# Kernel optimization log

Measured on AMD Instinct MI355X. Metric: run time of the kernel, lower is better.

## Reference

```python
import jax
import jax.numpy as jnp
from jax import lax

D_MODEL = 1024
BATCH = 32
SEQ = 256
DEPTH = 4
DEC_BATCH = 8
DEC_SEQ = 4096
PAST_LEN = 512

GRID_W = 64
HEAD_DIM = 64
A_HEADS = 8
A_KV_HEADS = 2
A_GROUPS = A_HEADS // A_KV_HEADS
A_WIDTH = A_HEADS * HEAD_DIM
B_HEADS = 8
B_NOPE = 64
B_ROPE = 32
B_VDIM = 64
B_KV_RANK = 128
B_WIDTH = B_HEADS * B_VDIM
C_HEADS = 8
C_WIDTH = C_HEADS * HEAD_DIM
C_DECAY_LORA = 64
C_AAA_LORA = 64
C_SHIFT_DIM = 3 * C_WIDTH + 2 * C_DECAY_LORA + 2 * C_AAA_LORA
N_BRANCHES = 3
IN_SPLITS = (A_WIDTH, A_KV_HEADS * HEAD_DIM, A_KV_HEADS * HEAD_DIM, A_WIDTH,
             B_HEADS * (B_NOPE + B_ROPE), B_KV_RANK, B_ROPE, B_WIDTH,
             C_SHIFT_DIM, C_WIDTH, N_BRANCHES * D_MODEL)
IN_DIM = sum(IN_SPLITS)
Q_BLOCK = 128
ROPE_THETA = 10000.0
NORM_EPS = 1e-6
C_GN_EPS = 64e-5


def _rmsnorm(x, w):
    xf = x.astype(jnp.float32)
    y = xf * lax.rsqrt(jnp.mean(xf * xf, axis=-1, keepdims=True) + NORM_EPS)
    return (y * w.astype(jnp.float32)).astype(x.dtype)


def _split_in(u):
    idx = []
    acc = 0
    for s in IN_SPLITS[:-1]:
        acc += s
        idx.append(acc)
    return jnp.split(u, idx, axis=-1)


def _modulation(cond, w, b):
    m = jax.nn.silu(cond) @ w + b
    return jnp.split(m, 3, axis=-1)


def _grid_positions(n_tokens):
    rows = n_tokens // GRID_W
    row = jnp.repeat(jnp.arange(rows, dtype=jnp.int32), GRID_W)
    col = jnp.tile(jnp.arange(GRID_W, dtype=jnp.int32), rows)
    return row, col


def _rope_1d(x, pos):
    half = x.shape[-1] // 2
    inv = ROPE_THETA ** (-jnp.arange(half, dtype=jnp.float32) / half)
    ang = pos.astype(jnp.float32)[:, None] * inv[None, :]
    cos = jnp.cos(ang)[:, None, :]
    sin = jnp.sin(ang)[:, None, :]
    xf = x.astype(jnp.float32)
    x1, x2 = xf[..., :half], xf[..., half:]
    out = jnp.concatenate([x1 * cos - x2 * sin, x2 * cos + x1 * sin], axis=-1)
    return out.astype(x.dtype)


def _rope_2d(x, row, col):
    half = x.shape[-1] // 2
    return jnp.concatenate([_rope_1d(x[..., :half], row), _rope_1d(x[..., half:], col)], axis=-1)


def _block_attention(q, k, v):
    bsz, sq = q.shape[0], q.shape[1]
    n_blocks = sq // Q_BLOCK
    scale = q.shape[-1] ** -0.5
    qb = jnp.swapaxes(q.reshape((bsz, n_blocks, Q_BLOCK) + q.shape[2:]), 0, 1)

    def one_block(q_blk):
        s = jnp.einsum('bqkgd,bskd->bkgqs', q_blk, k, preferred_element_type=jnp.float32) * scale
        p = jax.nn.softmax(s, axis=-1)
        return jnp.einsum('bkgqs,bskd->bqkgd', p.astype(v.dtype), v)

    o = lax.map(one_block, qb)
    return jnp.swapaxes(o, 0, 1).reshape(bsz, sq, -1)


def _shift_centered(s, mu_prev, mu_next):
    prev = jnp.pad(s[:, :-1], ((0, 0), (1, 0), (0, 0)))
    nxt = jnp.pad(s[:, 1:], ((0, 0), (0, 1), (0, 0)))
    return s + mu_prev * (prev - s) + mu_next * (nxt - s)


def _wkv_scan(s0, r, w, k, v, a_vec, b_vec, reverse):
    xs = tuple(jnp.moveaxis(t, 1, 0) for t in (r, w, k, v, a_vec, b_vec))

    def step(state, inp):
        r_t, w_t, k_t, v_t, a_t, b_t = inp
        sa = jnp.einsum('bhij,bhj->bhi', state, a_t)
        state = (state * w_t[:, :, None, :] + sa[..., None] * b_t[:, :, None, :]
                 + v_t[..., None] * k_t[:, :, None, :])
        y_t = jnp.einsum('bhij,bhj->bhi', state, r_t)
        return state, y_t

    s_fin, ys = lax.scan(step, s0, xs, reverse=reverse)
    return s_fin, jnp.moveaxis(ys, 0, 1)


def _branch_c(c_in, s0_f, s0_b, lp):
    f32 = jnp.float32
    bsz, t = c_in.shape[:2]
    x = _shift_centered(c_in, lp['c_mu_prev'], lp['c_mu_next']).astype(f32)
    wdt = C_WIDTH
    r = x[..., :wdt]
    k = x[..., wdt:2 * wdt]
    v = x[..., 2 * wdt:3 * wdt]
    wd = x[..., 3 * wdt:3 * wdt + 2 * C_DECAY_LORA].reshape(bsz, t, 2, C_DECAY_LORA)
    ad = x[..., 3 * wdt + 2 * C_DECAY_LORA:].reshape(bsz, t, 2, C_AAA_LORA)

    def hd(z):
        return z.reshape(bsz, t, C_HEADS, HEAD_DIM)

    w0 = lp['c_w0'].astype(f32)
    w_up = lp['c_w_up'].astype(f32)
    a0 = lp['c_a0'].astype(f32)
    a_up = lp['c_a_up'].astype(f32)
    k_a = lp['c_k_a'].astype(f32)
    r_k = lp['c_r_k'].astype(f32)
    rh, vh = hd(r), hd(v)
    kk = hd(k * lp['c_k_k'].astype(f32))
    kk = kk / jnp.maximum(jnp.sqrt(jnp.sum(kk * kk, axis=-1, keepdims=True)), 1e-12)
    ys, bonuses, finals = [], [], []
    for d, s0 in ((0, s0_f), (1, s0_b)):
        w_raw = w0[d] + jnp.tanh(wd[:, :, d]) @ w_up[d]
        decay = jnp.exp(-jnp.exp(-jax.nn.softplus(-w_raw) - 0.5))
        a = jax.nn.sigmoid(a0[d] + ad[:, :, d] @ a_up[d])
        k_d = hd(k * (1.0 + (a - 1.0) * k_a))
        s_fin, y_d = _wkv_scan(s0.astype(f32), rh, hd(decay), k_d, vh, -kk, kk * hd(a), reverse=(d == 1))
        ys.append(y_d)
        bonuses.append(jnp.sum(rh * k_d * r_k, axis=-1, keepdims=True) * vh)
        finals.append(s_fin)
    y = ys[0] + ys[1]
    mu = jnp.mean(y, axis=-1, keepdims=True)
    var = jnp.mean(jnp.square(y - mu), axis=-1, keepdims=True)
    yn = ((y - mu) * lax.rsqrt(var + C_GN_EPS)).reshape(bsz, t, wdt)
    yn = yn * lp['c_lnx_w'].astype(f32) + lp['c_lnx_b'].astype(f32)
    yn = yn + (bonuses[0] + bonuses[1]).reshape(bsz, t, wdt)
    return yn, finals[0], finals[1]


def _a_qkv(a_q, a_k, a_v, lp):
    bsz, t = a_q.shape[:2]
    q = _rmsnorm(a_q.reshape(bsz, t, A_HEADS, HEAD_DIM), lp['a_qnorm_w'])
    k = _rmsnorm(a_k.reshape(bsz, t, A_KV_HEADS, HEAD_DIM), lp['a_knorm_w'])
    v = a_v.reshape(bsz, t, A_KV_HEADS, HEAD_DIM)
    return q, k, v


def _mla_attend(q, ckv_all, kr_all, lp):
    bsz, s = ckv_all.shape[:2]
    k_nope = (ckv_all @ lp['b_w_uk']).reshape(bsz, s, B_HEADS, B_NOPE)
    k_rope = jnp.broadcast_to(kr_all[:, :, None, :], (bsz, s, B_HEADS, B_ROPE))
    k = jnp.concatenate([k_nope, k_rope], axis=-1)
    v = (ckv_all @ lp['b_w_uv']).reshape(bsz, s, B_HEADS, B_VDIM)
    return _block_attention(q[:, :, :, None, :], k, v)


def _merge(gates, ya, yb, yc, lp):
    ga, gb, gc = jnp.split(jax.nn.sigmoid(gates), 3, axis=-1)
    mixed = ga * (ya @ lp['w_oa']) + gb * (yb @ lp['w_ob']) + gc * (yc @ lp['w_oc'])
    return mixed @ lp['w_out']


def _context_mixer(h, lp):
    bsz, t = h.shape[:2]
    a_q, a_k, a_v, a_z, b_q, b_ckv, b_kr, b_z, c_in, c_z, gates = _split_in(h @ lp['w_in'])
    q, k, v = _a_qkv(a_q, a_k, a_v, lp)
    ya = _block_attention(q.reshape(bsz, t, A_KV_HEADS, A_GROUPS, HEAD_DIM), k, v) * jax.nn.silu(a_z)
    qb = b_q.reshape(bsz, t, B_HEADS, B_NOPE + B_ROPE)
    ckv = _rmsnorm(b_ckv, lp['b_kvnorm_w'])
    yb = _mla_attend(qb, ckv, b_kr, lp) * jax.nn.silu(b_z)
    s0 = jnp.zeros((bsz, C_HEADS, HEAD_DIM, HEAD_DIM), jnp.float32)
    yc, s_f, s_b = _branch_c(c_in, s0, s0, lp)
    yc = yc.astype(h.dtype) * jax.nn.silu(c_z)
    return _merge(gates, ya, yb, yc, lp), k, v, ckv, b_kr, s_f, s_b


def _latent_mixer(h, lp, row, col, ctx_k, ctx_v, ctx_ckv, ctx_kr, s0_f, s0_b):
    bsz, t = h.shape[:2]
    a_q, a_k, a_v, a_z, b_q, b_ckv, b_kr, b_z, c_in, c_z, gates = _split_in(h @ lp['w_in'])
    q, k, v = _a_qkv(a_q, a_k, a_v, lp)
    q = _rope_2d(q, row, col)
    k = _rope_2d(k, row, col)
    k_all = jnp.concatenate([k, ctx_k.astype(k.dtype)], axis=1)
    v_all = jnp.concatenate([v, ctx_v.astype(v.dtype)], axis=1)
    ya = _block_attention(q.reshape(bsz, t, A_KV_HEADS, A_GROUPS, HEAD_DIM), k_all, v_all) * jax.nn.silu(a_z)
    qb = b_q.reshape(bsz, t, B_HEADS, B_NOPE + B_ROPE)
    qb = jnp.concatenate([qb[..., :B_NOPE], _rope_2d(qb[..., B_NOPE:], row, col)], axis=-1)
    kr = _rope_2d(b_kr[:, :, None, :], row, col)[:, :, 0, :]
    ckv = _rmsnorm(b_ckv, lp['b_kvnorm_w'])
    ckv_all = jnp.concatenate([ckv, ctx_ckv.astype(ckv.dtype)], axis=1)
    kr_all = jnp.concatenate([kr, ctx_kr.astype(kr.dtype)], axis=1)
    yb = _mla_attend(qb, ckv_all, kr_all, lp) * jax.nn.silu(b_z)
    yc, _, _ = _branch_c(c_in, s0_f, s0_b, lp)
    yc = yc.astype(h.dtype) * jax.nn.silu(c_z)
    return _merge(gates, ya, yb, yc, lp)


def setup_inputs(seed: int = 0) -> dict:
    key = jax.random.key(seed)
    keys = list(jax.random.split(key, 48))

    def nrm(shape, scale):
        return jax.random.normal(keys.pop(), shape, jnp.float32) * scale

    def uni(shape, lo, hi):
        return jax.random.uniform(keys.pop(), shape, jnp.float32, lo, hi)

    D = D_MODEL
    return {
        'x_prompt': nrm((BATCH, SEQ, D), 1.0),
        'x_sample': nrm((DEC_BATCH, DEC_SEQ, D), 1.0),
        'cache_a_k': nrm((DEC_BATCH, DEPTH, PAST_LEN, A_KV_HEADS, HEAD_DIM), 1.0),
        'cache_a_v': nrm((DEC_BATCH, DEPTH, PAST_LEN, A_KV_HEADS, HEAD_DIM), 1.0),
        'cache_b_ckv': nrm((DEC_BATCH, DEPTH, PAST_LEN, B_KV_RANK), 1.0),
        'cache_b_krope': nrm((DEC_BATCH, DEPTH, PAST_LEN, B_ROPE), 1.0),
        'state_c_fwd': nrm((DEC_BATCH, DEPTH, C_HEADS, HEAD_DIM, HEAD_DIM), 1.0),
        'state_c_bwd': nrm((DEC_BATCH, DEPTH, C_HEADS, HEAD_DIM, HEAD_DIM), 1.0),
        'c': nrm((DEC_BATCH, D), 1.0),
        'c_ctx': nrm((D,), 1.0),
        'norm_w': 1.0 + nrm((DEPTH, D), 0.1),
        'w_mod': nrm((DEPTH, D, 3 * D), 0.5 * D ** -0.5),
        'b_mod': nrm((DEPTH, 3 * D), 0.02),
        'w_in': nrm((DEPTH, D, IN_DIM), D ** -0.5),
        'a_qnorm_w': 1.0 + nrm((DEPTH, HEAD_DIM), 0.1),
        'a_knorm_w': 1.0 + nrm((DEPTH, HEAD_DIM), 0.1),
        'b_kvnorm_w': 1.0 + nrm((DEPTH, B_KV_RANK), 0.1),
        'b_w_uk': nrm((DEPTH, B_KV_RANK, B_HEADS * B_NOPE), B_KV_RANK ** -0.5),
# ... rest of the reference not shown
```

## Files before the change

kernel.hip:

```cpp
#define ONE_LAUNCH 1
#include <hip/hip_runtime.h>
#include <hip/hip_cooperative_groups.h>
#include <stdint.h>
#include <stdio.h>
namespace cg = cooperative_groups;

typedef unsigned short bf16_t;
typedef short bf16x8 __attribute__((ext_vector_type(8)));
typedef float f32x16 __attribute__((ext_vector_type(16)));
typedef float f32x4 __attribute__((ext_vector_type(4)));
typedef float f32x2 __attribute__((ext_vector_type(2)));
typedef unsigned u32x4 __attribute__((ext_vector_type(4)));
typedef unsigned u32x2 __attribute__((ext_vector_type(2)));
#define DI __device__ __forceinline__
#define MFMA32(a, b, c) __builtin_amdgcn_mfma_f32_32x32x16_bf16((a), (b), (c), 0, 0, 0)

constexpr int NT = 40960;
constexpr int NCTX = 8192;
constexpr int NK = 45056;
constexpr int ULD = 3488;
constexpr int MODLD = 3072;
constexpr int SMEM_BYTES = 78848;

constexpr size_t OFF_WIN = 0;
// ... 352 lines not shown
      const u32x2 w = *(const u32x2*)qr;
      float v[4] = {lo16(w.x), hi16(w.x), lo16(w.y), hi16(w.y)}, pv[4];
#pragma unroll
      for (int i = 0; i < 4; ++i) pv[i] = shx<2>(v[i]);
      if (lat) {
        const int pos = ((lane & 7) >> 2) ? pcol : prow;
        const bool lower = (lane & 2) == 0;
        const float* cs = cs8 + (pos * 8 + (lane & 1) * 4) * 2;
#pragma unroll
        for (int i = 0; i < 4; ++i) { const float c = cs[i * 2], s = cs[i * 2 + 1]; v[i] = lower ? v[i] * c - pv[i] * s : v[i] * c + pv[i] * s; }
      }
      u32x2 o; o.x = pack2(v[0] * sc, v[1] * sc); o.y = pack2(v[2] * sc, v[3] * sc);
      *(u32x2*)qr = o; }
  }
  {
    const unsigned w = *(const unsigned*)(u + 1536 + lane * 2);
    float a = lo16(w), b = hi16(w);
    float ss = a * a + b * b;
ss = wave_sum(ss);
    const float rs = rsqrtf(ss * (1.0f / 128.0f) + 1e-6f);
    const float* nw = p.in[I_KVNW] + l * 128 + lane * 2;
    a = a * rs * nw[0]; b = b * rs * nw[1];
    bf16_t* CKVN = (bf16_t*)(p.ws + OFF_R2);
    *(unsigned*)(CKVN + (size_t)krow * 128 + lane * 2) = pack2(a, b);
    if (!lat) { float* o = p.out + OUT_CKV + ((size_t)(seq * 4 + l) * 256 + t) * 128 + lane * 2; *(f32x2*)o = (f32x2){a, b}; }
  }
  {
    float v = bf2f(u[1664 + (lane & 31)]);
    const float pv = shx<8>(v);
    if (!lat) { if (lane < 32) p.out[OUT_KR + ((size_t)(seq * 4 + l) * 256 + t) * 32 + lane] = v; }
    else {
      const int d = lane & 31; const int pos = (d >> 4) ? pcol : prow; const bool lower = (d & 8) == 0;
      const float* cs = cs8 + (pos * 8 + (d & 7)) * 2;
      v = lower ? v * cs[0] - pv * cs[1] : v * cs[0] + pv * cs[1];
    }
    if (lane < 32) ((bf16_t*)(p.ws + OFF_KRB))[(size_t)krow * 32 + lane] = f2bf(v);
  }
}
DI void post_cached_row(const Params& p, int l, int idx, int lane) {
  const int b = idx >> 9, j = idx & 511;
  const int kr0 = NCTX + b * 4608, krow = kr0 + 4096 + j;
  const size_t cb = ((size_t)(b * 4 + l) * 512 + j);
  bf16_t* KA = (bf16_t*)(p.ws + OFF_KA); bf16_t* VAT = (bf16_t*)(p.ws + OFF_VAT); bf16_t* CKVN = (bf16_t*)(p.ws + OFF_R2); bf16_t* KRB = (bf16_t*)(p.ws + OFF_KRB);
  { const f32x2 v = *(const f32x2*)(p.in[I_CAK] + cb * 128 + lane * 2); *(unsigned*)(KA + (size_t)krow * 128 + lane * 2) = pack2(v.x, v.y); }
  { const f32x2 v = *(const f32x2*)(p.in[I_CAV] + cb * 128 + lane * 2);
    bf16_t* vt = VAT + (size_t)128 * kr0 + (size_t)(lane * 2) * 4608 + perm16(4096 + j);
    vt[0] = f2bf(v.x); vt[4608] = f2bf(v.y); }
  { const f32x2 v = *(const f32x2*)(p.in[I_CCKV] + cb * 128 + lane * 2); *(unsigned*)(CKVN + (size_t)krow * 128 + lane * 2) = pack2(v.x, v.y); }
  if (lane < 32) KRB[(size_t)krow * 32 + lane] = f2bf(p.in[I_CKR][cb * 32 + lane]);
}
DI void phase_post(const Params& p, int l) {
  const int lane = otid() & 63, wid = __builtin_amdgcn_readfirstlane(otid() >> 6);
  for (int item = blockIdx.x; item < NT / 4 + 1024; item += gridDim.x) {
    if (item < NT / 4) post_row(p, l, item * 4 + wid, lane);
    else post_cached_row(p, l, (item - NT / 4) * 4 + wid, lane);
  }
}

DI void phase_upproj(const Params& p, char* smem) {
  const bf16_t* A = (const bf16_t*)(p.ws + OFF_R2);
  const bf16_t* W = (const bf16_t*)(p.ws + OFF_WU);
  bf16_t* KN = (bf16_t*)(p.ws + OFF_KN); bf16_t* VBT = (bf16_t*)(p.ws + OFF_VBT);
  const int ntiles = 352 * 8;
  for (int tile = blockIdx.x; tile < ntiles; tile += gridDim.x) {
    const int mt = tile >> 3, nt = tile & 7, m0 = mt * 128, n0 = nt * 128;
    f32x16 acc[2][2]; zero_acc<2>(acc);
    gemm_mainloop<2>(acc, A + (size_t)m0 * 128, 128, 64, W + (size_t)n0 * 128, 128, 128, smem);
    const int lane = otid() & 63, wid = __builtin_amdgcn_readfirstlane(otid() >> 6), wm = wid >> 1, wn = wid & 1, r = lane & 31, hh = lane >> 5;
    int seq, t0;
    if (m0 < NCTX) { seq = m0 >> 8; t0 = m0 & 255; } else { const int rr = m0 - NCTX; seq = 32 + rr / 4608; t0 = rr % 4608; }
#pragma unroll
    for (int j = 0; j < 2; ++j) {
      const int col = n0 + wn * 64 + j * 32 + r;
      if (n0 < 512) {
#pragma unroll
        for (int i = 0; i < 2; ++i) {
          bf16_t* kp = KN + (size_t)(m0 + wm * 64 + i * 32) * 512;
          const int lo = 4 * hh * 512 + col;
#pragma unroll
          for (int e = 0; e < 16; ++e) (kp + crowu(e) * 512)[lo] = f2bf(acc[i][j][e]);
        }
      } else {
        const int Tk = seq_tk(seq);
        bf16_t* vt = VBT + (size_t)512 * keyrow0(seq) + (size_t)(col - 512) * Tk;
#pragma unroll
        for (int i = 0; i < 2; ++i) {
          const int tt = t0 + wm * 64 + i * 32;
#pragma unroll
          for (int g2 = 0; g2 < 2; ++g2) {
            float v[8];
#pragma unroll
            for (int e = 0; e < 8; ++e) v[e] = acc[i][j][g2 * 8 + e];
            *(u32x4*)(vt + tt + 16 * g2 + 8 * hh) = pack8(v);
          }
        }
      }
    }
  }
}

template <int DQK>
DI void attn_item(const bf16_t* Qw, int q_ld, const bf16_t* K1, int k1_ld, const bf16_t* K2, int k2_ld,
                  const bf16_t* Vt, int vt_ld, int nkeys, bf16_t* Ow, int o_ld, char* smem) {
  constexpr int KS = DQK * 2 + 16;
  constexpr int KBYTES = 64 * KS;
  constexpr int VS = 144;
  constexpr int VBYTES = 64 * VS;
  constexpr int STAGE = KBYTES + VBYTES;
  constexpr int CPR = DQK / 8;
  constexpr int NKC = 64 * CPR / 256;
  constexpr int NS = DQK / 16;
  const int tid = otid(), lane = tid & 63, r = lane & 31, hh = lane >> 5;
  bf16x8 qf[NS];
#pragma unroll
  for (int s = 0; s < NS; ++s) qf[s] = *(const bf16x8*)(Qw + (size_t)r * q_ld + 16 * s + 8 * hh);
  f32x16 o[2];
#pragma unroll
  for (int n = 0; n < 2; ++n)
#pragma unroll
    for (int e = 0; e < 16; ++e) o[n][e] = 0.f;
  float m_run = -1e30f, lsum = 0.f;
  u32x4 rk[NKC], rv[2];
  int krow_[NKC], kc_[NKC];
#pragma unroll
  for (int q = 0; q < NKC; ++q) { const int id = q * 256 + tid; krow_[q] = id / CPR; kc_[q] = id % CPR; }
  const int vrow = tid >> 3, vc = tid & 7;
  auto gload = [&](int key0) {
#pragma unroll
    for (int q = 0; q < NKC; ++q) {
      const bf16_t* src = (DQK == 64 || kc_[q] < 8) ? K1 + (size_t)(key0 + krow_[q]) * k1_ld + kc_[q] * 8 : K2 + (size_t)(key0 + krow_[q]) * k2_ld + (kc_[q] - 8) * 8;
      rk[q] = *(const u32x4*)src;
    }
#pragma unroll
    for (int q = 0; q < 2; ++q) rv[q] = *(const u32x4*)(Vt + (size_t)(vrow + 32 * q) * vt_ld + key0 + vc * 8);
  };
  auto lstore = [&](int buf) {
    char* base = smem + buf * STAGE;
#pragma unroll
    for (int q = 0; q < NKC; ++q) *(u32x4*)(base + krow_[q] * KS + kc_[q] * 16) = rk[q];
#pragma unroll
    for (int q = 0; q < 2; ++q) *(u32x4*)(base + KBYTES + (vrow + 32 * q) * VS + vc * 16) = rv[q];
  };
  const int ntl = nkeys >> 6;
  gload(0); lstore(0);
  if (ntl > 1) gload(64);
  __syncthreads();
  for (int tl = 0; tl < ntl; ++tl) {
    const char* base = smem + (tl & 1) * STAGE;
    bf16x8 kf[2][NS], vf[2][2][2];
#pragma unroll
    for (int kb = 0; kb < 2; ++kb)
#pragma unroll
      for (int ks = 0; ks < NS; ++ks) kf[kb][ks] = *(const bf16x8*)(base + (kb * 32 + r) * KS + (2 * ks + hh) * 16);
    f32x16 s[2];
#pragma unroll
    for (int kb = 0; kb < 2; ++kb)
#pragma unroll
      for (int e = 0; e < 16; ++e) s[kb][e] = 0.f;
#pragma unroll
    for (int ks = 0; ks < NS; ++ks)
#pragma unroll
      for (int kb = 0; kb < 2; ++kb) s[kb] = MFMA32(kf[kb][ks], qf[ks], s[kb]);
#pragma unroll
    for (int kb = 0; kb < 2; ++kb)
#pragma unroll
      for (int s2 = 0; s2 < 2; ++s2)
#pragma unroll
        for (int n = 0; n < 2; ++n) vf[kb][s2][n] = *(const bf16x8*)(base + KBYTES + (32 * n + r) * VS + (kb * 32 + 16 * s2 + 8 * hh) * 2);
    float mx = s[0][0];
#pragma unroll
    for (int kb = 0; kb < 2; ++kb)
#pragma unroll
      for (int e = 0; e < 16; ++e) mx = fmaxf(mx, s[kb][e]);
    { const unsigned u = __float_as_uint(mx); auto sw = __builtin_amdgcn_permlane32_swap(u, u, false, false); mx = fmaxf(__uint_as_float(sw[0]), __uint_as_float(sw[1])); }
    const float m_new = fmaxf(m_run, mx);
    const float alpha = __builtin_amdgcn_exp2f(m_run - m_new);
    m_run = m_new;
    float ps = 0.f;
#pragma unroll
    for (int kb = 0; kb < 2; ++kb)
#pragma unroll
      for (int e = 0; e < 16; ++e) { const float pe = __builtin_amdgcn_exp2f(s[kb][e] - m_new); s[kb][e] = pe; ps += pe; }
    lsum = lsum * alpha + ps;
#pragma unroll
    for (int n = 0; n < 2; ++n)
#pragma unroll
      for (int e = 0; e < 16; ++e) o[n][e] *= alpha;
#pragma unroll
    for (int kb = 0; kb < 2; ++kb)
#pragma unroll
      for (int s2 = 0; s2 < 2; ++s2) {
        u32x4 pw;
        pw.x = pack2(s[kb][8 * s2 + 0], s[kb][8 * s2 + 1]); pw.y = pack2(s[kb][8 * s2 + 2], s[kb][8 * s2 + 3]);
        pw.z = pack2(s[kb][8 * s2 + 4], s[kb][8 * s2 + 5]); pw.w = pack2(s[kb][8 * s2 + 6], s[kb][8 * s2 + 7]);
        const bf16x8 pf = __builtin_bit_cast(bf16x8, pw);
#pragma unroll
        for (int n = 0; n < 2; ++n) o[n] = MFMA32(vf[kb][s2][n], pf, o[n]);
      }
    if (tl + 1 < ntl) { lstore((tl + 1) & 1); if (tl + 2 < ntl) gload((tl + 2) * 64); }
    __syncthreads();
  }
  lsum = xsum32(lsum);
  const float inv = 1.0f / lsum;
#pragma unroll
  for (int n = 0; n < 2; ++n)
#pragma unroll
    for (int g = 0; g < 4; ++g) {
      u32x2 w; w.x = pack2(o[n][4 * g] * inv, o[n][4 * g + 1] * inv); w.y = pack2(o[n][4 * g + 2] * inv, o[n][4 * g + 3] * inv);
      *(u32x2*)(Ow + (size_t)r * o_ld + 32 * n + 8 * g + 4 * hh) = w;
    }
}

DI void scan_item(const Params& p, int l, int seq, int hd, int dir, int rs, char* smem) {
  const int tid = otid(), lane = tid & 63, wv = __builtin_amdgcn_readfirstlane(tid >> 6);
  const int j8 = lane & 7, r = lane & 31, hh = lane >> 5;
  const bool lat = seq >= 32;
  const int T = lat ? 4096 : 256;
  const int row0 = lat ? NCTX + (seq - 32) * 4096 : seq * 256;
  float* vA = (float*)smem; float* vK = vA + 2048; float* vR = vK + 2048; float* vV = vR + 2048; float* vW = vV + 2048; float* vB = vW + 2048; float* ybuf = vB + 2048;
  char* raw = smem + 32768;
  char* wdx = smem + 57344; char* adx = smem + 61952;
  float* tmpb = (float*)(smem + 66816);
  const bf16_t* U = (const bf16_t*)(p.ws + OFF_U);
  bf16_t* Y = (bf16_t*)(p.ws + OFF_R2) + (dir ? (size_t)NT * 512 : 0);
  float* bonus = (float*)(p.ws + OFF_BONUS);
  const int lrow = 8 * wv + (lane >> 3), irow = rs * 32 + lrow;
  f32x2 S[4];
  if (lat) {
    const float* s0 = (dir ? opq(p.in[I_SB]) : opq(p.in[I_SF])) + ((size_t)((seq - 32) * 4 + l) * 8 + hd) * 4096 + irow * 64 + j8 * 8;
#pragma unroll
    for (int q = 0; q < 2; ++q) { const f32x4 v = *(const f32x4*)(s0 + 4 * q); S[2 * q] = (f32x2){v.x, v.y}; S[2 * q + 1] = (f32x2){v.z, v.w}; }
  } else {
#pragma unroll
    for (int q = 0; q < 4; ++q) S[q] = (f32x2){0.f, 0.f};
  }
  const int mat = wv >> 1, ntc = wv & 1, cch = ntc * 32 + r, hc = hd * 64 + cch;
  bf16x8 bfrag[4];
  {
    const float* W = (mat ? opq(p.in[I_AUP]) : opq(p.in[I_WUP])) + (size_t)(l * 2 + dir) * 64 * 512 + hc;
#pragma unroll
    for (int s4 = 0; s4 < 4; ++s4) {
      float w8[8];
#pragma unroll
      for (int j = 0; j < 8; ++j) w8[j] = W[(size_t)(16 * s4 + 8 * hh + j) * 512];
      bfrag[s4] = __builtin_bit_cast(bf16x8, pack8(w8));
    }
  }
  const float bias = (mat ? opq(p.in[I_A0]) : opq(p.in[I_W0]))[(l * 2 + dir) * 512 + hc];
  const float kav = p.in[I_KA][l * 512 + hc], rkv = p.in[I_RK][l * 512 + hc];
  float* muP = (float*)(smem + 75008); float* muN = muP + 320; float* kkL = muN + 320;
  {
    const float* mup = p.in[I_MUP] + l * 1792; const float* mun = p.in[I_MUN] + l * 1792;
    for (int e = tid; e < 320; e += 256) { const int g = e >> 6, c = e & 63; const int col = (g < 3 ? g * 512 + hd * 64 : (g == 3 ? 1536 + dir * 64 : 1664 + dir * 64)) + c; muP[e] = mup[col]; muN[e] = mun[col]; }
    if (tid < 64) kkL[tid] = p.in[I_KK][l * 512 + hd * 64 + tid];
  }
  const int nch = T >> 5;
  u32x4 pre[6];
  auto prefetch = [&](int t0) {
#pragma unroll
    for (int q = 0; q < 6; ++q) {
      const int id = q * 256 + tid;
      const int row = id / 40, cc = id - row * 40, g = cc >> 3, c8 = cc & 7;
      const int t = t0 - 1 + row;
      const int col = (g < 3 ? g * 512 + hd * 64 : (g == 3 ? 1536 + dir * 64 : 1664 + dir * 64)) + c8 * 8;
      u32x4 v = (u32x4){0u, 0u, 0u, 0u};
      if (id < 1360 && t >= 0 && t < T) v = *(const u32x4*)(U + (size_t)(row0 + t) * ULD + 1696 + col);
      pre[q] = v;
    }
  };
  prefetch((dir ? nch - 1 : 0) * 32);
  for (int ci = 0; ci < nch; ++ci) {
    const int t0 = (dir ? nch - 1 - ci : ci) * 32;
#pragma unroll
    for (int q = 0; q < 6; ++q) { const int id = q * 256 + tid; if (id < 1360) *(u32x4*)(raw + id * 16) = pre[q]; }
    __syncthreads();
    if (ci + 1 < nch) prefetch((dir ? nch - 2 - ci : ci + 1) * 32);
    {
      const int tt = tid >> 3, sub = tid & 7;
#pragma unroll 1
      for (int g = 0; g < 5; ++g) {
        const int col = (g < 3 ? g * 512 + hd * 64 : (g == 3 ? 1536 + dir * 64 : 1664 + dir * 64)) + sub * 8;
        float c[8], pv[8], nx[8], x[8];
        unpack8(*(const u32x4*)(raw + (tt + 1) * 640 + (g * 8 + sub) * 16), c);
        unpack8(*(const u32x4*)(raw + tt * 640 + (g * 8 + sub) * 16), pv);
        unpack8(*(const u32x4*)(raw + (tt + 2) * 640 + (g * 8 + sub) * 16), nx);
        const f32x4 mp0 = *(const f32x4*)(muP + g * 64 + sub * 8), mp1 = *(const f32x4*)(muP + g * 64 + sub * 8 + 4), mn0 = *(const f32x4*)(muN + g * 64 + sub * 8), mn1 = *(const f32x4*)(muN + g * 64 + sub * 8 + 4);
        const float mp[8] = {mp0.x, mp0.y, mp0.z, mp0.w, mp1.x, mp1.y, mp1.z, mp1.w}, mn[8] = {mn0.x, mn0.y, mn0.z, mn0.w, mn1.x, mn1.y, mn1.z, mn1.w};
#pragma unroll
        for (int i = 0; i < 8; ++i) x[i] = c[i] + mp[i] * (pv[i] - c[i]) + mn[i] * (nx[i] - c[i]);
        const int lo = tt * 64 + sub * 8;
        if (g == 0) { *(f32x4*)(vR + lo) = (f32x4){x[0], x[1], x[2], x[3]}; *(f32x4*)(vR + lo + 4) = (f32x4){x[4], x[5], x[6], x[7]}; }
        else if (g == 1) {
          float kk[8], ss = 0.f;
          const float* kkw = kkL + sub * 8;
#pragma unroll
          for (int i = 0; i < 8; ++i) { kk[i] = x[i] * kkw[i]; ss += kk[i] * kk[i]; }
          *(f32x4*)(vK + lo) = (f32x4){x[0], x[1], x[2], x[3]}; *(f32x4*)(vK + lo + 4) = (f32x4){x[4], x[5], x[6], x[7]};
          ss += shx<1>(ss); ss += shx<2>(ss); ss += shx<4>(ss);
          const float inv = 1.0f / fmaxf(sqrtf(ss), 1e-12f);
          *(f32x4*)(vA + lo) = (f32x4){kk[0] * inv, kk[1] * inv, kk[2] * inv, kk[3] * inv}; *(f32x4*)(vA + lo + 4) = (f32x4){kk[4] * inv, kk[5] * inv, kk[6] * inv, kk[7] * inv};
        }
        else if (g == 2) { *(f32x4*)(vV + lo) = (f32x4){x[0], x[1], x[2], x[3]}; *(f32x4*)(vV + lo + 4) = (f32x4){x[4], x[5], x[6], x[7]}; }
        else if (g == 3) { float th[8]; for (int i = 0; i < 8; ++i) th[i] = tanhf(x[i]); *(u32x4*)(wdx + tt * 144 + sub * 16) = pack8(th); }
        else { *(u32x4*)(adx + tt * 144 + sub * 16) = pack8(x); }
      }
    }
    __syncthreads();
    {
      f32x16 acc;
#pragma unroll
      for (int e = 0; e < 16; ++e) acc[e] = 0.f;
      const char* xb = mat ? adx : wdx;
#pragma unroll
      for (int s4 = 0; s4 < 4; ++s4) { const bf16x8 af = *(const bf16x8*)(xb + r * 144 + (16 * s4 + 8 * hh) * 2); acc = MFMA32(af, bfrag[s4], acc); }
      if (mat == 0) {
#pragma unroll
        for (int e = 0; e < 16; ++e) vW[crow(e, hh) * 64 + cch] = __expf(-0.6065306597126334f * sigmoidf_(bias + acc[e]));
      } else {
#pragma unroll
        for (int e = 0; e < 16; ++e) {
          const int ix = crow(e, hh) * 64 + cch;
          const float ag = sigmoidf_(bias + acc[e]);
          const float kk = vA[ix], k = vK[ix], rr = vR[ix];
          const float kd = k * (1.0f + (ag - 1.0f) * kav);
          vK[ix] = kd; vA[ix] = -kk; vB[ix] = kk * ag; tmpb[ix] = rr * kd * rkv;
        }
      }
    }
    __syncthreads();
    {
      const int tt = tid >> 3, sub = tid & 7;
      const f32x4 b0 = *(const f32x4*)(tmpb + tt * 64 + sub * 8), b1 = *(const f32x4*)(tmpb + tt * 64 + sub * 8 + 4);
      float bs = (b0.x + b0.y) + (b0.z + b0.w) + (b1.x + b1.y) + (b1.z + b1.w);
      bs += shx<1>(bs); bs += shx<2>(bs); bs += shx<4>(bs);
      if (sub == 0 && rs == 0) bonus[((size_t)(row0 + t0 + tt) * 8 + hd) * 2 + dir] = bs;
    }
    {
      f32x4 va[2], vw[2], vb[2], vk[2], vr[2]; float vi;
      int tt = dir ? 31 : 0;
      int vo = tt * 64 + j8 * 8;
#pragma unroll
      for (int q = 0; q < 2; ++q) { va[q] = *(const f32x4*)(vA + vo + 4 * q); vw[q] = *(const f32x4*)(vW + vo + 4 * q); vb[q] = *(const f32x4*)(vB + vo + 4 * q); vk[q] = *(const f32x4*)(vK + vo + 4 * q); vr[q] = *(const f32x4*)(vR + vo + 4 * q); }
      vi = vV[tt * 64 + irow];
      for (int si = 0; si < 32; ++si) {
        const int ttn = dir ? (si < 31 ? 30 - si : 0) : (si < 31 ? si + 1 : 31);
        const int von = ttn * 64 + j8 * 8;
        f32x2 pa2 = S[0] * (f32x2){va[0].x, va[0].y}, pa3 = S[1] * (f32x2){va[0].z, va[0].w};
        pa2 += S[2] * (f32x2){va[1].x, va[1].y}; pa3 += S[3] * (f32x2){va[1].z, va[1].w};
#pragma unroll
        for (int q = 0; q < 2; ++q) va[q] = *(const f32x4*)(vA + von + 4 * q);
        pa2 += pa3;
        const float sa = osum(pa2.x + pa2.y);
        const f32x2 sa2 = (f32x2){sa, sa}, vi2 = (f32x2){vi, vi};
        f32x2 py2, py3;
        S[0] = S[0] * (f32x2){vw[0].x, vw[0].y} + (sa2 * (f32x2){vb[0].x, vb[0].y} + vi2 * (f32x2){vk[0].x, vk[0].y}); py2 = S[0] * (f32x2){vr[0].x, vr[0].y};
        S[1] = S[1] * (f32x2){vw[0].z, vw[0].w} + (sa2 * (f32x2){vb[0].z, vb[0].w} + vi2 * (f32x2){vk[0].z, vk[0].w}); py3 = S[1] * (f32x2){vr[0].z, vr[0].w};
        S[2] = S[2] * (f32x2){vw[1].x, vw[1].y} + (sa2 * (f32x2){vb[1].x, vb[1].y} + vi2 * (f32x2){vk[1].x, vk[1].y}); py2 += S[2] * (f32x2){vr[1].x, vr[1].y};
        S[3] = S[3] * (f32x2){vw[1].z, vw[1].w} + (sa2 * (f32x2){vb[1].z, vb[1].w} + vi2 * (f32x2){vk[1].z, vk[1].w}); py3 += S[3] * (f32x2){vr[1].z, vr[1].w};
#pragma unroll
        for (int q = 0; q < 2; ++q) { vw[q] = *(const f32x4*)(vW + von + 4 * q); vb[q] = *(const f32x4*)(vB + von + 4 * q); vk[q] = *(const f32x4*)(vK + von + 4 * q); vr[q] = *(const f32x4*)(vR + von + 4 * q); }
        vi = vV[ttn * 64 + irow];
        py2 += py3;
        const float py = osum(py2.x + py2.y);
        if (j8 == 0) ybuf[tt * 32 + lrow] = py;
        tt = ttn;
      }
    }
    __syncthreads();
    {
      const int tt = tid >> 3, sub = tid & 7;
      const f32x4 y0 = *(const f32x4*)(ybuf + tt * 32 + sub * 4);
      u32x2 w; w.x = pack2(y0.x, y0.y); w.y = pack2(y0.z, y0.w);
      *(u32x2*)(Y + (size_t)(row0 + t0 + tt) * 512 + hd * 64 + rs * 32 + sub * 4) = w;
    }
    __syncthreads();
  }
  if (!lat) {
    float* o = opq(p.out) + (dir ? OUT_SB : OUT_SF) + ((size_t)(seq * 4 + l) * 8 + hd) * 4096 + irow * 64 + j8 * 8;
#pragma unroll
    for (int q = 0; q < 2; ++q) *(f32x4*)(o + 4 * q) = (f32x4){S[2 * q].x, S[2 * q].y, S[2 * q + 1].x, S[2 * q + 1].y};
  }
}

DI void phase_mixers(const Params& p, int l, char* smem, int part = 0) {
  const int tid = otid(), wid = __builtin_amdgcn_readfirstlane(tid >> 6);
  unsigned* cnt = (unsigned*)(p.ws + OFF_CNT) + l + 4 * part;
  int* slot = (int*)(smem + SMEM_BYTES - 16);
  bf16_t* U = (bf16_t*)(p.ws + OFF_U);
  const bf16_t* KA = (const bf16_t*)(p.ws + OFF_KA); const bf16_t* VAT = (const bf16_t*)(p.ws + OFF_VAT);
  const bf16_t* KN = (const bf16_t*)(p.ws + OFF_KN); const bf16_t* VBT = (const bf16_t*)(p.ws + OFF_VBT); const bf16_t* KRB = (const bf16_t*)(p.ws + OFF_KRB);
  const int NITEMS = 256 + 4096 + 2048;
  bool first = true;
  for (;;) {
    int item;
    if (first && part == 0 && blockIdx.x < 256) { item = blockIdx.x; }
    else {
      if (tid == 0) *slot = (int)atomicAdd(cnt, 1u) + (part == 0 ? 256 : 0);
      __syncthreads();
      item = __builtin_amdgcn_readfirstlane(*slot);
      __syncthreads();
    }
    first = false;
    if (item >= NITEMS) break;
#ifdef PROBE_SPLIT
    { const bool isscan = item < 256 || (item >= 256 + 4096 && item < 256 + 4096 + 1024); if ((part != 1) != isscan) continue; }
#endif
    int kind, seq, a, qt;
    if (item < 256) { kind = 0; seq = 32 + (item >> 5); a = (item >> 2) & 7; qt = item & 3; }
    else if (item < 256 + 2048) { const int k = item - 256; kind = 1; seq = 32 + (k >> 8); a = (k >> 7) & 1; qt = k & 127; }
    else if (item < 256 + 4096) { const int k = item - 256 - 2048; kind = 2; seq = 32 + (k >> 8); a = (k >> 5) & 7; qt = k & 31; }
    else if (item < 256 + 4096 + 1024) { const int k = item - 256 - 4096; kind = 0; seq = k >> 5; a = (k >> 2) & 7; qt = k & 3; }
    else if (item < 256 + 4096 + 1536) { const int k = item - 256 - 4096 - 1024; kind = 1; seq = k >> 4; a = (k >> 3) & 1; qt = k & 7; }
    else { const int k = item - 256 - 4096 - 1536; kind = 2; seq = k >> 4; a = (k >> 1) & 7; qt = k & 1; }
    const int kr0 = keyrow0(seq), Tk = seq_tk(seq);
    const int row0 = seq < 32 ? seq * 256 : NCTX + (seq - 32) * 4096;
    if (kind == 0) scan_item(p, l, seq, a, qt & 1, qt >> 1, smem);
    else if (kind == 1) {
      const int qh = a * 4 + wid;
      bf16_t* q = U + (size_t)(row0 + qt * 32) * ULD + qh * 64;
      attn_item<64>(q, ULD, KA + (size_t)kr0 * 128 + a * 64, 128, nullptr, 0, VAT + (size_t)128 * kr0 + (size_t)(a * 64) * Tk, Tk, Tk, q, ULD, smem);
    } else {
      bf16_t* q = U + (size_t)(row0 + qt * 128 + wid * 32) * ULD + 768 + a * 96;
      attn_item<96>(q, ULD, KN + (size_t)kr0 * 512 + a * 64, 512, KRB + (size_t)kr0 * 32, 32, VBT + (size_t)512 * kr0 + (size_t)(a * 64) * Tk, Tk, Tk, q, ULD, smem);
    }
  }
}

DI void cpost_row(const Params& p, int l, int row, int lane) {
  int seq, t; row_decode(row, seq, t);
  const int T = seq < 32 ? 256 : 4096;
  const bf16_t* YF = (const bf16_t*)(p.ws + OFF_R2); const bf16_t* YB = YF + (size_t)NT * 512;
  bf16_t* u = (bf16_t*)(p.ws + OFF_U) + (size_t)row * ULD + 1696;
  const float* bonus = (const float*)(p.ws + OFF_BONUS);
  float yf[8], yb[8], y[8];
  unpack8(*(const u32x4*)(YF + (size_t)row * 512 + lane * 8), yf);
  unpack8(*(const u32x4*)(YB + (size_t)row * 512 + lane * 8), yb);
  float s = 0.f;
#pragma unroll
  for (int i = 0; i < 8; ++i) { y[i] = yf[i] + yb[i]; s += y[i]; }
  s += shx<1>(s); s += shx<2>(s); s += shx<4>(s);
  const float mu = s * (1.0f / 64.0f);
  float q = 0.f;
#pragma unroll
  for (int i = 0; i < 8; ++i) { y[i] -= mu; q += y[i] * y[i]; }
  q += shx<1>(q); q += shx<2>(q); q += shx<4>(q);
  const float rs = rsqrtf(q * (1.0f / 64.0f) + 64e-5f);
  const int col = 1024 + lane * 8;
  float c[8], pv[8], nx[8];
  unpack8(*(const u32x4*)(u + col), c);
  if (t > 0) unpack8(*(const u32x4*)(u - ULD + col), pv); else { for (int i = 0; i < 8; ++i) pv[i] = 0.f; }
  if (t < T - 1) unpack8(*(const u32x4*)(u + ULD + col), nx); else { for (int i = 0; i < 8; ++i) nx[i] = 0.f; }
  const float* mup = p.in[I_MUP] + l * 1792 + col; const float* mun = p.in[I_MUN] + l * 1792 + col;
  const float* lw = p.in[I_LNW] + l * 512 + lane * 8; const float* lb = p.in[I_LNB] + l * 512 + lane * 8;
  const f32x2 bsv = *(const f32x2*)(bonus + ((size_t)row * 8 + (lane >> 3)) * 2);
  const float bs = bsv.x + bsv.y;
  float o[8];
#pragma unroll
  for (int i = 0; i < 8; ++i) { const float v = c[i] + mup[i] * (pv[i] - c[i]) + mun[i] * (nx[i] - c[i]); o[i] = y[i] * rs * lw[i] + lb[i] + bs * v; }
  *(u32x4*)(u + lane * 8) = pack8(o);
}
DI void phase_renorm_cpost(const Params& p, int l) {
  const int lane = otid() & 63, wid = __builtin_amdgcn_readfirstlane(otid() >> 6);
  for (int item = blockIdx.x; item < NT / 4; item += gridDim.x) { const int row = item * 4 + wid; norm_row(p, l, row, lane); cpost_row(p, l, row, lane); }
}

DI void phase_zgemm(const Params& p, char* smem) {
  const bf16_t* H = (const bf16_t*)(p.ws + OFF_R1);
  const bf16_t* W = (const bf16_t*)(p.ws + OFF_WIN) + (size_t)3584 * 1024;
  bf16_t* U = (bf16_t*)(p.ws + OFF_U);
  const int ntiles = 320 * 12;
  for (int tile = blockIdx.x; tile < ntiles; tile += gridDim.x) {
    const int mt = tile / 12, nt = tile % 12, m0 = mt * 128, n0 = nt * 128;
    f32x16 acc[2][2]; zero_acc<2>(acc);
    gemm_mainloop<2>(acc, H + (size_t)m0 * 1024, 1024, 64, W + (size_t)n0 * 1024, 1024, 1024, smem);
    const int lane = otid() & 63, wid = __builtin_amdgcn_readfirstlane(otid() >> 6), wm = wid >> 1, wn = wid & 1, r = lane & 31, hh = lane >> 5;
#pragma unroll
    for (int j = 0; j < 2; ++j) {
      const int col = n0 + wn * 64 + j * 32 + r;
      const int br = col >> 9, cc = col & 511;
      const int ucol = br == 0 ? cc : (br == 1 ? 768 + (cc >> 6) * 96 + (cc & 63) : 1696 + cc);
#pragma unroll
      for (int i = 0; i < 2; ++i) {
        bf16_t* up = U + (size_t)(m0 + wm * 64 + i * 32) * ULD;
        const int lo = 4 * hh * ULD + ucol;
        bf16_t yv[16];
#pragma unroll
        for (int e = 0; e < 16; ++e) yv[e] = (up + crowu(e) * ULD)[lo];
#pragma unroll
        for (int e = 0; e < 16; ++e) (up + crowu(e) * ULD)[lo] = f2bf(bf2f(yv[e]) * siluf_(acc[i][j][e]));
      }
    }
  }
}

DI void phase_merge(const Params& p, char* smem) {
  const bf16_t* H = (const bf16_t*)(p.ws + OFF_R1);
  const bf16_t* WG = (const bf16_t*)(p.ws + OFF_WIN) + (size_t)5120 * 1024;
  const bf16_t* WO = (const bf16_t*)(p.ws + OFF_WO);
  const bf16_t* U = (const bf16_t*)(p.ws + OFF_U);
  bf16_t* MX = (bf16_t*)(p.ws + OFF_R2);
  const int ntiles = 320 * 16;
  for (int tile = blockIdx.x; tile < ntiles; tile += gridDim.x) {
    const int mt = tile >> 4, nt = tile & 15, m0 = mt * 128, n0 = nt * 64;
    f32x16 mix[2][1]; zero_acc<1>(mix);
    f32x16 gs[2][1]; zero_acc<1>(gs);
#pragma unroll 1
    for (int step = 0; step < 6; ++step) {
      const int br = step >> 1, isT = step & 1;
      const int acol = br == 0 ? 0 : (br == 1 ? 768 : 1696);
      const bf16_t* Ap = isT ? U + (size_t)m0 * ULD + acol : H + (size_t)m0 * 1024;
      const bf16_t* Bp = isT ? WO + (size_t)(br * 1024 + n0) * 512 : WG + (size_t)(br * 1024 + n0) * 1024;
      f32x16 cur[2][1]; zero_acc<1>(cur);
      gemm_mainloop<1>(cur, Ap, isT ? ULD : 1024, (isT && br == 1) ? 96 : 64, Bp, isT ? 512 : 1024, isT ? 512 : 1024, smem);
      if (isT) {
#pragma unroll
        for (int i = 0; i < 2; ++i)
#pragma unroll
          for (int e = 0; e < 16; ++e) mix[i][0][e] += gs[i][0][e] * cur[i][0][e];
      } else {
#pragma unroll
        for (int i = 0; i < 2; ++i)
#pragma unroll
          for (int e = 0; e < 16; ++e) gs[i][0][e] = sigmoidf_(cur[i][0][e]);
      }
    }
    const int lane = otid() & 63, wid = __builtin_amdgcn_readfirstlane(otid() >> 6), wm = wid >> 1, wn = wid & 1, r = lane & 31, hh = lane >> 5;
    const int col = n0 + wn * 32 + r;
#pragma unroll
    for (int i = 0; i < 2; ++i) {
      bf16_t* mp = MX + (size_t)(m0 + wm * 64 + i * 32) * 1024;
      const int lo = 4 * hh * 1024 + col;
#pragma unroll
      for (int e = 0; e < 16; ++e) (mp + crowu(e) * 1024)[lo] = f2bf(mix[i][0][e]);
    }
  }
}

DI void phase_out(const Params& p, int l, char* smem) {
  const bf16_t* MX = (const bf16_t*)(p.ws + OFF_R2);
  const bf16_t* W = (const bf16_t*)(p.ws + OFF_WOUT);
  const int ntiles = 320 * 8;
  for (int tile = blockIdx.x; tile < ntiles; tile += gridDim.x) {
    const int mt = tile >> 3, nt = tile & 7, m0 = mt * 128, n0 = nt * 128;
    f32x16 acc[2][2]; zero_acc<2>(acc);
    gemm_mainloop<2>(acc, MX + (size_t)m0 * 1024, 1024, 64, W + (size_t)n0 * 1024, 1024, 1024, smem);
    const int lane = otid() & 63, wid = __builtin_amdgcn_readfirstlane(otid() >> 6), wm = wid >> 1, wn = wid & 1, r = lane & 31, hh = lane >> 5;
    const int jm = m0 < NCTX ? 0 : 1 + ((m0 - NCTX) >> 12);
    const float* gate = (const float*)(p.ws + OFF_MOD) + ((size_t)l * 9 + jm) * MODLD + 2048;
    const float* xsrc = x_row_ptr(p, l, m0);
#pragma unroll
    for (int j = 0; j < 2; ++j) {
      const int col = n0 + wn * 64 + j * 32 + r;
      const float gv = gate[col];
      const int lo = 4 * hh * 1024 + col;
#pragma unroll
      for (int i = 0; i < 2; ++i) {
        const float* xs = xsrc + (size_t)(wm * 64 + i * 32) * 1024;
        float* xo = p.out + (size_t)(m0 + wm * 64 + i * 32) * 1024;
        float xv[16];
#pragma unroll
        for (int e = 0; e < 16; ++e) xv[e] = (xs + crowu(e) * 1024)[lo];
#pragma unroll
        for (int e = 0; e < 16; ++e) (xo + crowu(e) * 1024)[lo] = xv[e] + gv * acc[i][j][e];
      }
    }
  }
}

DI void phase_final(const Params& p) {
  const int lane = otid() & 63, wid = __builtin_amdgcn_readfirstlane(otid() >> 6);
  const float* nw = p.in[I_FNW];
  for (int item = blockIdx.x; item < NT / 4; item += gridDim.x) {
    float* x = p.out + (size_t)(item * 4 + wid) * 1024;
    f32x4 v[4]; float ss = 0.f;
#pragma unroll
    for (int i = 0; i < 4; ++i) { v[i] = *(const f32x4*)(x + lane * 4 + 256 * i); ss += v[i].x * v[i].x + v[i].y * v[i].y + v[i].z * v[i].z + v[i].w * v[i].w; }
ss = wave_sum(ss);
    const float rs = rsqrtf(ss * (1.0f / 1024.0f) + 1e-6f);
#pragma unroll
    for (int i = 0; i < 4; ++i) { const f32x4 w = *(const f32x4*)(nw + lane * 4 + 256 * i); *(f32x4*)(x + lane * 4 + 256 * i) = (f32x4){v[i].x * rs * w.x, v[i].y * rs * w.y, v[i].z * rs * w.z, v[i].w * rs * w.w}; }
  }
}

constexpr int NPHASES = 1 + 4 * 9 + 1;
__global__ void __launch_bounds__(256, 2) fwd_kernel(Params p0) {
  __shared__ __attribute__((aligned(16))) char smem[SMEM_BYTES];
  cg::grid_group grid = cg::this_grid();
  const int ph_begin = p0.ph_begin, ph_end = p0.ph_end;
  for (int ph = ph_begin; ph < ph_end; ++ph) {
    auto kp = __builtin_amdgcn_kernarg_segment_ptr();
    asm volatile("" : "+s"(kp));
    typedef const __attribute__((address_space(4))) Params CParams;
    CParams* kpp = (CParams*)kp;
    Params p;
#pragma unroll
    for (int i = 0; i < 35; ++i) p.in[i] = kpp->in[i];
    p.out = kpp->out; p.ws = kpp->ws; p.ph_begin = ph_begin; p.ph_end = ph_end;
    if (ph == 0) phase_prologue(p, smem);
    else if (ph == NPHASES - 1) phase_final(p);
    else {
      const int l = (ph - 1) / 9, sp = (ph - 1) % 9;
#ifdef PROBE_SP
      if (sp == PROBE_SP) {
        switch (sp) {
          case 0: phase_norm_convert(p, l, smem); break;
          case 1: phase_gemm1(p, l, smem); break;
          case 3: phase_upproj(p, smem); break;
          case 5: phase_renorm_cpost(p, l); break;
          case 7: phase_merge(p, smem); break;
          default: break;
        }
        grid.sync();
      }
#endif
      switch (sp) {
        case 0: phase_norm_convert(p, l, smem); break;
        case 1: phase_gemm1(p, l, smem); break;
        case 2: phase_post(p, l); break;
        case 3: phase_upproj(p, smem); break;
#ifdef PROBE_SPLIT
        case 4:
#if PROBE_SPLIT == 2
                phase_mixers(p, l, smem, 2); grid.sync();
#endif
                phase_mixers(p, l, smem, 0); grid.sync();
                phase_mixers(p, l, smem, 1); break;
#else
        case 4: phase_mixers(p, l, smem); break;
#endif
        case 5: phase_renorm_cpost(p, l); break;
        case 6: phase_zgemm(p, smem); break;
        case 7: phase_merge(p, smem); break;
        default: phase_out(p, l, smem); break;
      }
    }
    if (ph + 1 < ph_end) grid.sync();
  }
}

extern "C" void kernel_launch(void* const* d_in, const int* in_sizes, int n_in, void* d_out, int out_size, void* d_ws, size_t ws_size, hipStream_t stream) {
  if (ws_size < WS_NEED || n_in < 35) { fprintf(stderr, "workspace too small: %zu < %zu\n", ws_size, WS_NEED); return; }
  static int grid_blocks = 0;
  if (!grid_blocks) {
    int dev = 0, cus = 0, per_cu = 0;
    hipGetDevice(&dev);
    hipDeviceGetAttribute(&cus, hipDeviceAttributeMultiprocessorCount, dev);
    hipOccupancyMaxActiveBlocksPerMultiprocessor(&per_cu, fwd_kernel, 256, 0);
    if (per_cu < 1) per_cu = 1;
    if (per_cu > 2) per_cu = 2;
    grid_blocks = cus * per_cu;
  }
  Params p{};
  for (int i = 0; i < 35; ++i) p.in[i] = (const float*)d_in[i];
  p.out = (float*)d_out; p.ws = (char*)d_ws;
#ifndef ONE_LAUNCH
  for (int ph = 0; ph < NPHASES; ++ph) {
    p.ph_begin = ph; p.ph_end = ph + 1;
    hipLaunchKernelGGL(fwd_kernel, dim3(grid_blocks), dim3(256), 0, stream, p);
  }
#else
  p.ph_begin = 0; p.ph_end = NPHASES;
  void* args[] = {&p};
  hipError_t e = hipLaunchCooperativeKernel((void*)fwd_kernel, dim3(grid_blocks), dim3(256), args, 0, stream);
  if (e != hipSuccess) fprintf(stderr, "cooperative launch failed: %s (grid %d)\n", hipGetErrorString(e), grid_blocks);
#endif
}
```

Before: 17.69 ms.

## Shard mixer work queue, widen merge tiles, skip unit rescale in attention

```diff
diff --git a/kernel.hip b/kernel.hip
--- a/kernel.hip
+++ b/kernel.hip
@@ -528,6 +528,7 @@
     for (int kb = 0; kb < 2; ++kb)
 #pragma unroll
       for (int ks = 0; ks < NS; ++ks) kf[kb][ks] = *(const bf16x8*)(base + (kb * 32 + r) * KS + (2 * ks + hh) * 16);
+    __builtin_amdgcn_sched_barrier(0);
     f32x16 s[2];
 #pragma unroll
     for (int kb = 0; kb < 2; ++kb)
@@ -543,6 +544,7 @@
       for (int s2 = 0; s2 < 2; ++s2)
 #pragma unroll
         for (int n = 0; n < 2; ++n) vf[kb][s2][n] = *(const bf16x8*)(base + KBYTES + (32 * n + r) * VS + (kb * 32 + 16 * s2 + 8 * hh) * 2);
+    __builtin_amdgcn_sched_barrier(0);
     float mx = s[0][0];
 #pragma unroll
     for (int kb = 0; kb < 2; ++kb)
@@ -558,10 +560,12 @@
 #pragma unroll
       for (int e = 0; e < 16; ++e) { const float pe = __builtin_amdgcn_exp2f(s[kb][e] - m_new); s[kb][e] = pe; ps += pe; }
     lsum = lsum * alpha + ps;
-#pragma unroll
-    for (int n = 0; n < 2; ++n)
-#pragma unroll
-      for (int e = 0; e < 16; ++e) o[n][e] *= alpha;
+    if (__builtin_amdgcn_ballot_w64(alpha != 1.0f) != 0ull) {
+#pragma unroll
+      for (int n = 0; n < 2; ++n)
+#pragma unroll
+        for (int e = 0; e < 16; ++e) o[n][e] *= alpha;
+    }
 #pragma unroll
     for (int kb = 0; kb < 2; ++kb)
 #pragma unroll
@@ -760,34 +764,32 @@
 
 DI void phase_mixers(const Params& p, int l, char* smem, int part = 0) {
   const int tid = otid(), wid = __builtin_amdgcn_readfirstlane(tid >> 6);
-  unsigned* cnt = (unsigned*)(p.ws + OFF_CNT) + l + 4 * part;
+  unsigned* cnt = (unsigned*)(p.ws + OFF_CNT) + l * 8;
   int* slot = (int*)(smem + SMEM_BYTES - 16);
   bf16_t* U = (bf16_t*)(p.ws + OFF_U);
   const bf16_t* KA = (const bf16_t*)(p.ws + OFF_KA); const bf16_t* VAT = (const bf16_t*)(p.ws + OFF_VAT);
   const bf16_t* KN = (const bf16_t*)(p.ws + OFF_KN); const bf16_t* VBT = (const bf16_t*)(p.ws + OFF_VBT); const bf16_t* KRB = (const bf16_t*)(p.ws + OFF_KRB);
-  const int NITEMS = 256 + 4096 + 2048;
+  const int QLEN = 256 + 256 + 128 + 64 + 64;
   bool first = true;
+  int xq = blockIdx.x & 7, tries = 0;
   for (;;) {
-    int item;
-    if (first && part == 0 && blockIdx.x < 256) { item = blockIdx.x; }
-    else {
-      if (tid == 0) *slot = (int)atomicAdd(cnt, 1u) + (part == 0 ? 256 : 0);
+    int kind, seq, a, qt;
+    if (first && blockIdx.x < 256) {
+      const int item = blockIdx.x; kind = 0; seq = 32 + (item >> 5); a = (item >> 2) & 7; qt = item & 3;
+      first = false;
+    } else {
+      first = false;
+      if (tid == 0) *slot = (int)atomicAdd(cnt + xq, 1u);
       __syncthreads();
-      item = __builtin_amdgcn_readfirstlane(*slot);
+      const int i = __builtin_amdgcn_readfirstlane(*slot);
       __syncthreads();
-    }
-    first = false;
-    if (item >= NITEMS) break;
-#ifdef PROBE_SPLIT
-    { const bool isscan = item < 256 || (item >= 256 + 4096 && item < 256 + 4096 + 1024); if ((part != 1) != isscan) continue; }
-#endif
-    int kind, seq, a, qt;
-    if (item < 256) { kind = 0; seq = 32 + (item >> 5); a = (item >> 2) & 7; qt = item & 3; }
-    else if (item < 256 + 2048) { const int k = item - 256; kind = 1; seq = 32 + (k >> 8); a = (k >> 7) & 1; qt = k & 127; }
-    else if (item < 256 + 4096) { const int k = item - 256 - 2048; kind = 2; seq = 32 + (k >> 8); a = (k >> 5) & 7; qt = k & 31; }
-    else if (item < 256 + 4096 + 1024) { const int k = item - 256 - 4096; kind = 0; seq = k >> 5; a = (k >> 2) & 7; qt = k & 3; }
-    else if (item < 256 + 4096 + 1536) { const int k = item - 256 - 4096 - 1024; kind = 1; seq = k >> 4; a = (k >> 3) & 1; qt = k & 7; }
-    else { const int k = item - 256 - 4096 - 1536; kind = 2; seq = k >> 4; a = (k >> 1) & 7; qt = k & 1; }
+      if (i >= QLEN) { if (++tries >= 8) break; xq = (xq + 1) & 7; continue; }
+      if (i < 256) { const int g = xq + 8 * (i >> 7); kind = 1; seq = 32 + (g >> 1); a = g & 1; qt = i & 127; }
+      else if (i < 512) { const int j = i - 256; const int g = xq + 8 * (j >> 5); kind = 2; seq = 32 + (g >> 3); a = g & 7; qt = j & 31; }
+      else if (i < 640) { const int j = i - 512; kind = 0; seq = xq + 8 * (j >> 5); a = (j >> 2) & 7; qt = j & 3; }
+      else if (i < 704) { const int j = i - 640; kind = 1; seq = xq + 8 * (j >> 4); a = (j >> 3) & 1; qt = j & 7; }
+      else { const int j = i - 704; kind = 2; seq = xq + 8 * (j >> 4); a = (j >> 1) & 7; qt = j & 1; }
+    }
     const int kr0 = keyrow0(seq), Tk = seq_tk(seq);
     const int row0 = seq < 32 ? seq * 256 : NCTX + (seq - 32) * 4096;
     if (kind == 0) scan_item(p, l, seq, a, qt & 1, qt >> 1, smem);
@@ -875,39 +877,46 @@
   const bf16_t* WO = (const bf16_t*)(p.ws + OFF_WO);
   const bf16_t* U = (const bf16_t*)(p.ws + OFF_U);
   bf16_t* MX = (bf16_t*)(p.ws + OFF_R2);
-  const int ntiles = 320 * 16;
+  const int ntiles = 320 * 8;
   for (int tile = blockIdx.x; tile < ntiles; tile += gridDim.x) {
-    const int mt = tile >> 4, nt = tile & 15, m0 = mt * 128, n0 = nt * 64;
-    f32x16 mix[2][1]; zero_acc<1>(mix);
-    f32x16 gs[2][1]; zero_acc<1>(gs);
+    const int mt = tile >> 3, nt = tile & 7, m0 = mt * 128, n0 = nt * 128;
+    f32x16 mix[2][2]; zero_acc<2>(mix);
+    unsigned gs[2][2][8];
 #pragma unroll 1
     for (int step = 0; step < 6; ++step) {
       const int br = step >> 1, isT = step & 1;
       const int acol = br == 0 ? 0 : (br == 1 ? 768 : 1696);
       const bf16_t* Ap = isT ? U + (size_t)m0 * ULD + acol : H + (size_t)m0 * 1024;
       const bf16_t* Bp = isT ? WO + (size_t)(br * 1024 + n0) * 512 : WG + (size_t)(br * 1024 + n0) * 1024;
-      f32x16 cur[2][1]; zero_acc<1>(cur);
-      gemm_mainloop<1>(cur, Ap, isT ? ULD : 1024, (isT && br == 1) ? 96 : 64, Bp, isT ? 512 : 1024, isT ? 512 : 1024, smem);
+      f32x16 cur[2][2]; zero_acc<2>(cur);
+      gemm_mainloop<2>(cur, Ap, isT ? ULD : 1024, (isT && br == 1) ? 96 : 64, Bp, isT ? 512 : 1024, isT ? 512 : 1024, smem);
       if (isT) {
 #pragma unroll
         for (int i = 0; i < 2; ++i)
 #pragma unroll
-          for (int e = 0; e < 16; ++e) mix[i][0][e] += gs[i][0][e] * cur[i][0][e];
+          for (int j = 0; j < 2; ++j)
+#pragma unroll
+            for (int e = 0; e < 8; ++e) { mix[i][j][2 * e] += lo16(gs[i][j][e]) * cur[i][j][2 * e]; mix[i][j][2 * e + 1] += hi16(gs[i][j][e]) * cur[i][j][2 * e + 1]; }
       } else {
 #pragma unroll
         for (int i = 0; i < 2; ++i)
 #pragma unroll
-          for (int e = 0; e < 16; ++e) gs[i][0][e] = sigmoidf_(cur[i][0][e]);
+          for (int j = 0; j < 2; ++j)
+#pragma unroll
+            for (int e = 0; e < 8; ++e) gs[i][j][e] = pack2(sigmoidf_(cur[i][j][2 * e]), sigmoidf_(cur[i][j][2 * e + 1]));
       }
     }
     const int lane = otid() & 63, wid = __builtin_amdgcn_readfirstlane(otid() >> 6), wm = wid >> 1, wn = wid & 1, r = lane & 31, hh = lane >> 5;
-    const int col = n0 + wn * 32 + r;
-#pragma unroll
-    for (int i = 0; i < 2; ++i) {
-      bf16_t* mp = MX + (size_t)(m0 + wm * 64 + i * 32) * 1024;
-      const int lo = 4 * hh * 1024 + col;
-#pragma unroll
-      for (int e = 0; e < 16; ++e) (mp + crowu(e) * 1024)[lo] = f2bf(mix[i][0][e]);
+#pragma unroll
+    for (int j = 0; j < 2; ++j) {
+      const int col = n0 + wn * 64 + j * 32 + r;
+#pragma unroll
+      for (int i = 0; i < 2; ++i) {
+        bf16_t* mp = MX + (size_t)(m0 + wm * 64 + i * 32) * 1024;
+        const int lo = 4 * hh * 1024 + col;
+#pragma unroll
+        for (int e = 0; e < 16; ++e) (mp + crowu(e) * 1024)[lo] = f2bf(mix[i][j][e]);
+      }
     }
   }
 }
@@ -994,16 +1003,7 @@
         case 1: phase_gemm1(p, l, smem); break;
         case 2: phase_post(p, l); break;
         case 3: phase_upproj(p, smem); break;
-#ifdef PROBE_SPLIT
-        case 4:
-#if PROBE_SPLIT == 2
-                phase_mixers(p, l, smem, 2); grid.sync();
-#endif
-                phase_mixers(p, l, smem, 0); grid.sync();
-                phase_mixers(p, l, smem, 1); break;
-#else
         case 4: phase_mixers(p, l, smem); break;
-#endif
         case 5: phase_renorm_cpost(p, l); break;
         case 6: phase_zgemm(p, smem); break;
         case 7: phase_merge(p, smem); break;
```

After: 17.21 ms. 1.03x faster.
